# Performance work log

Hardware: AMD Instinct MI355X
Metric: run time of the kernel (lower is better)

Reference implementation:

```python
import math
import jax
import jax.numpy as jnp
from jax import lax
import numpy as np


D_MODEL = 1024
BATCH = 2
SEQ = 16384
DEPTH = 2

GRID_W = 64
CTX_LEN = 256
BRANCH_W = D_MODEL // 2
N_BRANCH = 3
EPS = 1e-6
GLA_HEADS = 4
GLA_DV = BRANCH_W // GLA_HEADS
GLA_DK = GLA_DV // 2
GLA_KW = GLA_HEADS * GLA_DK
GLA_VW = GLA_HEADS * GLA_DV
GLA_RANK = 16
GLA_GATE_NORM = 16.0
GLA_CHUNK = 64
ATTN_HD = 64
ATTN_HEADS = BRANCH_W // ATTN_HD
ATTN_KV_HEADS = ATTN_HEADS // 4
ATTN_GROUP = ATTN_HEADS // ATTN_KV_HEADS
ATTN_QW = ATTN_HEADS * ATTN_HD
ATTN_KVW = ATTN_KV_HEADS * ATTN_HD
Q_BLOCK = 128
ROPE_THETA = 10000.0
HY_W = BRANCH_W
HY_ORDER = 2
HY_EMB = 33
HY_BANDS = (HY_EMB - 1) // 2
HY_FFN = 64
HY_SHORT = 3
HY_MOD_SHIFT = 0.05
HY_DECAY_SHORT_PCT = 0.3
HY_DECAY_LONG_PCT = 1.5
HY_DECAY_TARGET = 1e-2
N_FILT = 2 * HY_ORDER * HY_W
SPLITS = (GLA_KW, GLA_KW, GLA_VW, GLA_VW, GLA_RANK, GLA_RANK,
          ATTN_QW, ATTN_KVW, ATTN_KVW, ATTN_QW,
          (HY_ORDER + 1) * HY_W, HY_W,
          N_BRANCH * D_MODEL)
N_IN = sum(SPLITS)


def rms_norm(a):
    af = a.astype(jnp.float32)
    return (af * lax.rsqrt(jnp.mean(af * af, axis=-1, keepdims=True) + EPS)).astype(a.dtype)


def heads(a, n):
    return a.reshape(a.shape[:-1] + (n, a.shape[-1] // n))


def rev(a):
    return a[:, ::-1]


def split_proj(p):
    idx = [int(i) for i in np.cumsum(SPLITS)[:-1]]
    return jnp.split(p, idx, axis=-1)


def axial_rope_angles(L):
    t = jnp.arange(L)
    row = (t // GRID_W).astype(jnp.float32)
    col = (t % GRID_W).astype(jnp.float32)
    half = ATTN_HD // 2
    inv = ROPE_THETA ** (-jnp.arange(0, half, 2, dtype=jnp.float32) / half)
    return jnp.concatenate([row[:, None] * inv, col[:, None] * inv], axis=-1)


def apply_rope(a, ang):
    af = a.astype(jnp.float32).reshape(a.shape[:-1] + (ATTN_HD // 2, 2))
    cos = jnp.cos(ang)[None, :, None, :]
    sin = jnp.sin(ang)[None, :, None, :]
    a0, a1 = af[..., 0], af[..., 1]
    out = jnp.stack([a0 * cos - a1 * sin, a0 * sin + a1 * cos], axis=-1)
    return out.reshape(a.shape).astype(a.dtype)


def gla_decays(af, ab, wa_f, ba_f, wa_b, ba_b):
    gf = jax.nn.log_sigmoid((af @ wa_f + ba_f).astype(jnp.float32)) / GLA_GATE_NORM
    gb = jax.nn.log_sigmoid((ab @ wa_b + ba_b).astype(jnp.float32)) / GLA_GATE_NORM
    return heads(gf, GLA_HEADS), heads(gb, GLA_HEADS)


def gla_scan(q, k, v, g, s0):
    b_, L, H, _ = q.shape
    dv = v.shape[-1]
    nc = L // GLA_CHUNK

    def chunks(a):
        return a.reshape(b_, nc, GLA_CHUNK, H, a.shape[-1]).transpose(1, 0, 3, 2, 4)

    mask = jnp.tril(jnp.ones((GLA_CHUNK, GLA_CHUNK), dtype=bool))[:, :, None]

    def step(s, inp):
        qc, kc, vc, gc = inp
        bcum = jnp.cumsum(gc, axis=2)
        blast = bcum[:, :, -1:, :]
        diff = bcum[:, :, :, None, :] - bcum[:, :, None, :, :]
        decay = jnp.exp(jnp.where(mask, diff, -jnp.inf))
        att = jnp.einsum('bhid,bhjd,bhijd->bhij', qc, kc, decay)
        o = (jnp.einsum('bhij,bhjv->bhiv', att, vc)
             + jnp.einsum('bhid,bhdv->bhiv', qc * jnp.exp(bcum), s))
        s_new = (jnp.exp(blast[:, :, 0, :])[..., None] * s
                 + jnp.einsum('bhjd,bhjv->bhdv', kc * jnp.exp(blast - bcum), vc))
        return s_new, o

    s_fin, o = lax.scan(step, s0, (chunks(q), chunks(k), chunks(v), chunks(g)))
    o = o.transpose(1, 0, 3, 2, 4).reshape(b_, L, H, dv)
    return o, s_fin


def gla_final_state(k, v, g):
    bcum = jnp.cumsum(g, axis=1)
    w = jnp.exp(bcum[:, -1:] - bcum)
    return jnp.einsum('blhd,blhv->bhdv', k * w, v)


def gla_out(o, norm_w, z):
    o = rms_norm(o) * norm_w.astype(jnp.float32)
    return o.reshape(o.shape[:2] + (GLA_VW,)).astype(z.dtype) * jax.nn.silu(z)


def attend(qg, keys, vals):
    s = jnp.einsum('bqgrd,bkgd->bgrqk', qg, keys).astype(jnp.float32) * (ATTN_HD ** -0.5)
    p = jax.nn.softmax(s, axis=-1).astype(vals.dtype)
    return jnp.einsum('bgrqk,bkgd->bqgrd', p, vals)


def attn_latent(q, k, v, k_ctx, v_ctx):
    b_, L = q.shape[0], q.shape[1]
    nb = L // Q_BLOCK
    keys = jnp.concatenate([k, k_ctx], axis=1)
    vals = jnp.concatenate([v, v_ctx], axis=1)
    qb = q.reshape(b_, nb, Q_BLOCK, ATTN_KV_HEADS, ATTN_GROUP, ATTN_HD).transpose(1, 0, 2, 3, 4, 5)
    o = lax.map(lambda qblk: attend(qblk, keys, vals), qb)
    return o.transpose(1, 0, 2, 3, 4, 5).reshape(b_, L, ATTN_QW)


def qk_norm(a, gain):
    return rms_norm(a) * gain


def short_conv(u, w, bias):
    L = u.shape[1]
    pad = HY_SHORT // 2
    up = jnp.pad(u, ((0, 0), (pad, pad), (0, 0)))
    out = bias
    for i in range(HY_SHORT):
        out = out + up[:, i:i + L] * w[i]
    return out


def hyena_filters(L, f1_w, f1_b, f1_freq, f2_w, f2_b, f2_freq, f3_w):
    f32 = jnp.float32
    t = jnp.linspace(0.0, 1.0, L, dtype=f32)[:, None]
    w = 2.0 * math.pi * jnp.arange(L, dtype=f32)[:, None] / L
    fr = jnp.linspace(1e-4, HY_BANDS - 1, HY_BANDS, dtype=f32)[None]
    emb = jnp.concatenate([t, jnp.cos(fr * w), -jnp.sin(fr * w)], axis=-1)
    h = jnp.sin(f1_freq.astype(f32) * (emb @ f1_w.astype(f32) + f1_b.astype(f32)))
    h = jnp.sin(f2_freq.astype(f32) * (h @ f2_w.astype(f32) + f2_b.astype(f32)))
    h = h @ f3_w.astype(f32)
    deltas = jnp.abs(jnp.linspace(math.log(HY_DECAY_TARGET) / HY_DECAY_SHORT_PCT,
                                  math.log(HY_DECAY_TARGET) / HY_DECAY_LONG_PCT, N_FILT, dtype=f32))
    h = h * (jnp.exp(-t * deltas) + HY_MOD_SHIFT)
    h = h / jnp.sum(jnp.abs(h), axis=0, keepdims=True)
    return h.reshape(L, HY_ORDER, 2, HY_W)


def bidir_long_conv(z, hf, hb):
    L = z.shape[1]
    filt = jnp.concatenate([hf, jnp.zeros_like(hf[:1]), hb[:0:-1]], axis=0)
    ff = jnp.fft.rfft(filt, axis=0)
    zf = jnp.fft.rfft(z, n=2 * L, axis=1)
    return jnp.fft.irfft(zf * ff[None], n=2 * L, axis=1)[:, :L]


def hyena_mix(u, conv_w, conv_b, f1_w, f1_b, f1_freq, f2_w, f2_b, f2_freq, f3_w, skip):
    L = u.shape[1]
    u = short_conv(u, conv_w, conv_b)
    v, x1, x2 = jnp.split(u, HY_ORDER + 1, axis=-1)
    h = hyena_filters(L, f1_w, f1_b, f1_freq, f2_w, f2_b, f2_freq, f3_w)
    z = v.astype(jnp.float32)
    for o, gt in enumerate((x1, x2)):
        z = gt.astype(jnp.float32) * (bidir_long_conv(z, h[:, o, 0], h[:, o, 1])
                                      + skip[o].astype(jnp.float32) * z)
    return z.astype(u.dtype)


def merge_branches(y_gla, y_attn, y_hy, mg, w_g, w_a, w_h, w_o):
    m = jax.nn.sigmoid(mg.astype(jnp.float32)).astype(y_gla.dtype)
    m_g, m_a, m_h = jnp.split(m, N_BRANCH, axis=-1)
    y = m_g * (y_gla @ w_g) + m_a * (y_attn @ w_a) + m_h * (y_hy @ w_h)
    return y @ w_o


def setup_inputs(seed: int = 0) -> dict:
    key = jax.random.key(seed)
    ks = jax.random.split(key, 32)
    f32 = jnp.float32
    D = D_MODEL

    def nrm(k, shape, scale):
        return scale * jax.random.normal(k, shape, f32)

    return {
        'x': nrm(ks[0], (BATCH, SEQ, D), 1.0),
        'c': nrm(ks[1], (BATCH, D), 1.0),
        'ctx': nrm(ks[2], (BATCH, CTX_LEN, D), 1.0),
        'c_ctx': nrm(ks[3], (D,), 1.0),
        'w_ada': nrm(ks[4], (DEPTH, D, 3 * D), 0.5 * D ** -0.5),
        'b_ada': nrm(ks[5], (DEPTH, 3 * D), 0.02),
        'w_in': nrm(ks[6], (DEPTH, D, N_IN), D ** -0.5),
        'gla_wa_f': nrm(ks[7], (DEPTH, GLA_RANK, GLA_KW), GLA_RANK ** -0.5),
        'gla_ba_f': nrm(ks[8], (DEPTH, GLA_KW), 0.1),
        'gla_wa_b': nrm(ks[9], (DEPTH, GLA_RANK, GLA_KW), GLA_RANK ** -0.5),
        'gla_ba_b': nrm(ks[10], (DEPTH, GLA_KW), 0.1),
        'gla_norm': 1.0 + nrm(ks[11], (DEPTH, GLA_DV), 0.02),
        'attn_qnorm': 1.0 + nrm(ks[12], (DEPTH, ATTN_HD), 0.02),
        'attn_knorm': 1.0 + nrm(ks[13], (DEPTH, ATTN_HD), 0.02),
        'hy_conv_w': nrm(ks[14], (DEPTH, HY_SHORT, (HY_ORDER + 1) * HY_W), HY_SHORT ** -0.5),
        'hy_conv_b': nrm(ks[15], (DEPTH, (HY_ORDER + 1) * HY_W), 0.02),
        'hy_f1_w': nrm(ks[16], (DEPTH, HY_EMB, HY_FFN), HY_EMB ** -0.5),
        'hy_f1_b': nrm(ks[17], (DEPTH, HY_FFN), 0.1),
        'hy_f1_freq': 1.0 + nrm(ks[18], (DEPTH, HY_FFN), 0.02),
        'hy_f2_w': nrm(ks[19], (DEPTH, HY_FFN, HY_FFN), HY_FFN ** -0.5),
        'hy_f2_b': nrm(ks[20], (DEPTH, HY_FFN), 0.1),
        'hy_f2_freq': 1.0 + nrm(ks[21], (DEPTH, HY_FFN), 0.02),
        'hy_f3_w': nrm(ks[22], (DEPTH, HY_FFN, N_FILT), HY_FFN ** -0.5),
        'hy_skip': nrm(ks[23], (DEPTH, HY_ORDER, HY_W), 0.5),
        'w_br_gla': nrm(ks[24], (DEPTH, BRANCH_W, D), BRANCH_W ** -0.5),
        'w_br_attn': nrm(ks[25], (DEPTH, BRANCH_W, D), BRANCH_W ** -0.5),
        'w_br_hy': nrm(ks[26], (DEPTH, BRANCH_W, D), BRANCH_W ** -0.5),
        'w_out': nrm(ks[27], (DEPTH, D, D), D ** -0.5),
        'final_norm': 1.0 + nrm(ks[28], (D,), 0.02),
    }


def reference(x, c, ctx, c_ctx, w_ada, b_ada, w_in, gla_wa_f, gla_ba_f, gla_wa_b, gla_ba_b,
              gla_norm, attn_qnorm, attn_knorm, hy_conv_w, hy_conv_b, hy_f1_w, hy_f1_b,
              hy_f1_freq, hy_f2_w, hy_f2_b, hy_f2_freq, hy_f3_w, hy_skip, w_br_gla, w_br_attn,
              w_br_hy, w_out, final_norm):
    b_ = x.shape[0]
    L = x.shape[1]
    Lc = ctx.shape[1]
    ang = axial_rope_angles(L)
    s_lat = jax.nn.silu(c)
    s_ctx = jax.nn.silu(c_ctx)
    zero_state = jnp.zeros((b_, GLA_HEADS, GLA_DK, GLA_DV), jnp.float32)
    gla_scale = GLA_DK ** -0.5

    for l in range(DEPTH):
        need_ctx = l < DEPTH - 1
        shift, scale, gate = jnp.split(s_lat @ w_ada[l] + b_ada[l], 3, axis=-1)
        shift_c, scale_c, gate_c = jnp.split(s_ctx @ w_ada[l] + b_ada[l], 3, axis=-1)
# ... rest of the reference not shown
```

## Files before the change

### kernel.hip

```cpp
#include <hip/hip_runtime.h>
#include <hip/hip_cooperative_groups.h>
#include <cstdio>
namespace cg = cooperative_groups;

typedef unsigned short u16;
typedef __attribute__((ext_vector_type(8))) short bf16x8;
typedef __attribute__((ext_vector_type(16))) float f32x16;
typedef __attribute__((ext_vector_type(4))) unsigned u32x4;
typedef __attribute__((ext_vector_type(2))) unsigned u32x2;
#define DI __device__ __forceinline__
#define MFMA(a, b, c) __builtin_amdgcn_mfma_f32_32x32x16_bf16((a), (b), (c), 0, 0, 0)

#ifndef MULTI_LAUNCH
#define MULTI_LAUNCH 0
#endif

constexpr int D = 1024, NBATCH = 2, L = 16384, LC = 256, TB = L + LC, R = NBATCH * TB;
constexpr int NIN = 7968;
constexpr int NP = 2208;
constexpr int NCH = 2688;
constexpr int PC_GQ = 0, PC_GK = 256, PC_GZ = 512, PC_AF = 1024, PC_AQ = 1056, PC_AK = 1568, PC_AZ = 1696;
constexpr int CH_YU = 0, CH_YZ = 1536, CH_GV = 2048, CH_AV = 2560;
constexpr int NCK = 260;
constexpr float EPS = 1e-6f;
// ... 52 lines not shown
  u.z = pack2(x[8 * s + 4], x[8 * s + 5]); u.w = pack2(x[8 * s + 6], x[8 * s + 7]);
  return __builtin_bit_cast(bf16x8, u);
}
DI bf16x8 ld2x64(const u16* p0, const u16* p1) {
  u32x2 a = *(const u32x2*)p0, b = *(const u32x2*)p1;
  u32x4 u; u.x = a.x; u.y = a.y; u.z = b.x; u.w = b.y;
  return __builtin_bit_cast(bf16x8, u);
}
DI float2 cmul(float2 a, float2 b) { return make_float2(a.x * b.x - a.y * b.y, a.x * b.y + a.y * b.x); }
DI float2 cadd(float2 a, float2 b) { return make_float2(a.x + b.x, a.y + b.y); }
DI float2 csub(float2 a, float2 b) { return make_float2(a.x - b.x, a.y - b.y); }

DI const float* xrow_in(const Params& p, int layer, int row) {
  int b = row / TB, tk = row - b * TB;
  if (tk < LC) return (layer == 0 ? p.ctx : (const float*)(p.ws + OFF_CTX1)) + (size_t)(b * LC + tk) * D;
  return (layer == 0 ? p.x : (const float*)p.out) + (size_t)(b * L + tk - LC) * D;
}
DI float* xrow_out(const Params& p, int row) {
  int b = row / TB, tk = row - b * TB;
  if (tk < LC) return (float*)(p.ws + OFF_CTX1) + (size_t)(b * LC + tk) * D;
  return p.out + (size_t)(b * L + tk - LC) * D;
}
DI const float* pk(const Params& p, int off) { return (const float*)(p.ws + OFF_PK) + off; }
DI int modvec_of(int row) { int b = row / TB, tk = row - b * TB; return tk < LC ? 2 : b; }

struct ALoadN {
  const u16* A; int lda;
  template <int BM> DI void fetch(u32x4 (&r)[BM / 64], int k0, int tid) const {
#pragma unroll
    for (int i = 0; i < BM / 64; ++i) { int q = tid + NT * i; r[i] = *(const u32x4*)(A + (size_t)(q >> 3) * lda + k0 + (q & 7) * 8); }
  }
  template <int BM> DI void commit(const u32x4 (&r)[BM / 64], u16* As, int tid) const {
#pragma unroll
    for (int i = 0; i < BM / 64; ++i) { int q = tid + NT * i; *(u32x4*)(As + (q >> 3) * LDT + (q & 7) * 8) = r[i]; }
  }
};
struct ALoadT {
  const u16* A; size_t chs;
  template <int BM> DI void fetch(u32x4 (&r)[BM / 64], int k0, int tid) const {
#pragma unroll
    for (int i = 0; i < 2; ++i) { int q = tid + NT * i; r[i] = *(const u32x4*)(A + (size_t)(k0 + (q >> 4)) * chs + (q & 15) * 8); }
  }
  template <int BM> DI void commit(const u32x4 (&r)[BM / 64], u16* As, int tid) const {
#pragma unroll
    for (int i = 0; i < 2; ++i) {
      int q = tid + NT * i; int ch = q >> 4, t0 = (q & 15) * 8;
      unsigned w[4] = {r[i].x, r[i].y, r[i].z, r[i].w};
#pragma unroll
      for (int e = 0; e < 4; ++e) { As[(t0 + 2 * e) * LDT + ch] = (u16)(w[e] & 0xffffu); As[(t0 + 2 * e + 1) * LDT + ch] = (u16)(w[e] >> 16); }
    }
  }
};

template <int BM, class AL, int KSU = 4>
DI void gemm_tile(const AL& al, const u16* __restrict__ Bt, int ldb, int K, char* smem, f32x16 (&acc)[BM / 128][2]) {
  u16* As = (u16*)smem;
  u16* Bs = As + 2 * BM * LDT;
  const int tid = threadIdx.x, lane = tid & 63, wid = tid >> 6, r = lane & 31, h = lane >> 5;
  const int wm = wid & 3, wn = wid >> 2;
  u32x4 ra[BM / 64], rb[2];
  const int KT = K >> 6;
  al.template fetch<BM>(ra, 0, tid);
#pragma unroll
  for (int i = 0; i < 2; ++i) { int q = tid + NT * i; rb[i] = *(const u32x4*)(Bt + (size_t)(q >> 3) * ldb + (q & 7) * 8); }
  __syncthreads();
  al.template commit<BM>(ra, As, tid);
#pragma unroll
  for (int i = 0; i < 2; ++i) { int q = tid + NT * i; *(u32x4*)(Bs + (q >> 3) * LDT + (q & 7) * 8) = rb[i]; }
  __syncthreads();
  for (int kt = 0; kt < KT; ++kt) {
    const int cur = kt & 1;
    if (kt + 1 < KT) {
      al.template fetch<BM>(ra, (kt + 1) * 64, tid);
#pragma unroll
      for (int i = 0; i < 2; ++i) { int q = tid + NT * i; rb[i] = *(const u32x4*)(Bt + (size_t)(q >> 3) * ldb + (kt + 1) * 64 + (q & 7) * 8); }
    }
    const u16* Ac = As + cur * BM * LDT;
    const u16* Bc = Bs + cur * 128 * LDT;
#pragma unroll KSU
    for (int ks = 0; ks < 4; ++ks) {
      bf16x8 a[BM / 128], b[2];
#pragma unroll
      for (int i = 0; i < BM / 128; ++i) a[i] = *(const bf16x8*)(Ac + (wm * (BM / 4) + i * 32 + r) * LDT + ks * 16 + h * 8);
#pragma unroll
      for (int j = 0; j < 2; ++j) b[j] = *(const bf16x8*)(Bc + (wn * 64 + j * 32 + r) * LDT + ks * 16 + h * 8);
#pragma unroll
      for (int i = 0; i < BM / 128; ++i)
#pragma unroll
        for (int j = 0; j < 2; ++j) acc[i][j] = MFMA(a[i], b[j], acc[i][j]);
    }
    if (kt + 1 < KT) {
      al.template commit<BM>(ra, As + (cur ^ 1) * BM * LDT, tid);
#pragma unroll
      for (int i = 0; i < 2; ++i) { int q = tid + NT * i; *(u32x4*)(Bs + (cur ^ 1) * 128 * LDT + (q >> 3) * LDT + (q & 7) * 8) = rb[i]; }
    }
    __syncthreads();
  }
}

DI void phase0(const Params& p, char* smem) {
  const int tid = threadIdx.x, lane = tid & 63, wid = tid >> 6, bid = blockIdx.x, nb = gridDim.x;
  float* sm = (float*)smem;
  {
    float* PKW = (float*)(p.ws + OFF_PK);
    const int gt = bid * NT + tid, gn = nb * NT;
#define PKCP(src, off, cnt) for (int i = gt; i < (cnt); i += gn) PKW[(off) + i] = (src)[i];
    PKCP(p.wa_f, PK_WAF, 8192) PKCP(p.ba_f, PK_BAF, 512) PKCP(p.wa_b, PK_WAB, 8192) PKCP(p.ba_b, PK_BAB, 512)
    PKCP(p.gla_norm, PK_GN, 256) PKCP(p.qnorm, PK_QN, 128) PKCP(p.knorm, PK_KN, 128) PKCP(p.conv_w, PK_CW, 9216)
    PKCP(p.conv_b, PK_CB, 3072) PKCP(p.skip, PK_SK, 2048) PKCP(p.final_norm, PK_FN, 1024) PKCP(p.f3_w, PK_F3, 262144)
#undef PKCP
  }
  float* mod = (float*)(p.ws + OFF_MOD);
  for (int task = bid; task < 96; task += nb) {
    const int l = task / 48, cb = task % 48, col = cb * 64 + lane;
    const float* W = p.w_ada + (size_t)l * 1024 * 3072;
    float a0 = 0.f, a1 = 0.f, a2 = 0.f;
#pragma unroll 8
    for (int k = wid * 128; k < wid * 128 + 128; ++k) {
      float wv = W[(size_t)k * 3072 + col];
      a0 += silu_f(p.c[k]) * wv; a1 += silu_f(p.c[1024 + k]) * wv; a2 += silu_f(p.c_ctx[k]) * wv;
    }
    __syncthreads();
    sm[(wid * 3 + 0) * 64 + lane] = a0; sm[(wid * 3 + 1) * 64 + lane] = a1; sm[(wid * 3 + 2) * 64 + lane] = a2;
    __syncthreads();
    if (tid < 192) {
      int v = tid >> 6; float s = p.b_ada[l * 3072 + col];
      for (int w = 0; w < 8; ++w) s += sm[(w * 3 + v) * 64 + lane];
      mod[(l * 3 + v) * 3072 + col] = s;
    }
    __syncthreads();
  }
  for (int it = bid; it < (2 * TB) / 8; it += nb) {
    const int gr = it * 8 + wid, l = gr / TB, rr = gr - l * TB;
    const bool lat = rr < L; const int t = lat ? rr : rr - L; const int Lq = lat ? L : LC;
    float* em = sm + wid * 104; float* h1 = em + 40;
    __syncthreads();
    if (lane < 33) {
      float v;
      if (lane == 0) v = (float)t / (float)(Lq - 1);
      else {
        int bi = (lane - 1) & 15; float fr = 1e-4f + (float)bi * ((15.f - 1e-4f) / 15.f);
        float w = 6.283185307179586f * (float)t / (float)Lq;
        v = (lane <= 16) ? cosf(fr * w) : -sinf(fr * w);
      }
      em[lane] = v;
    }
    __syncthreads();
    {
// ... 15 lines not shown
    constexpr int T_IN = 16 * 249, T_BR = 8 * 32, T_OUT = 16 * 32, T_LAYER = T_IN + 3 * T_BR + T_OUT;
    float* tile = sm;
    for (int task = bid; task < 2 * T_LAYER; task += nb) {
      const int l = task / T_LAYER; int tt = task - l * T_LAYER;
      const float* src; u16* dst; int K, N, kt, ntile;
      char* wt = p.ws + OFF_WT + (size_t)l * WT_LAYER;
      if (tt < T_IN) { src = p.w_in + (size_t)l * 1024 * NIN; dst = (u16*)wt; K = 1024; N = NIN; kt = tt / 249; ntile = tt % 249; }
      else if (tt < T_IN + 3 * T_BR) {
        tt -= T_IN; int br = tt / T_BR; tt -= br * T_BR;
        src = (br == 0 ? p.w_g : (br == 1 ? p.w_a : p.w_h)) + (size_t)l * 512 * 1024; dst = (u16*)(wt + WT_IN + br * WT_BR);
        K = 512; N = 1024; kt = tt / 32; ntile = tt % 32;
      } else { tt -= T_IN + 3 * T_BR; src = p.w_o + (size_t)l * 1024 * 1024; dst = (u16*)(wt + WT_IN + 3 * WT_BR); K = 1024; N = 1024; kt = tt / 32; ntile = tt % 32; }
      const int k0 = kt * 64, n0 = ntile * 32;
#pragma unroll
      for (int i = 0; i < 4; ++i) { int kk = (tid >> 5) + 16 * i, nn = tid & 31; tile[kk * 33 + nn] = src[(size_t)(k0 + kk) * N + n0 + nn]; }
      __syncthreads();
#pragma unroll
      for (int i = 0; i < 4; ++i) { int nn = (tid >> 6) + 8 * i, kk = tid & 63; dst[(size_t)(n0 + nn) * K + k0 + kk] = f2bf(tile[kk * 33 + nn]); }
      __syncthreads();
    }
  }
}

DI void phase_norm(const Params& p, int l) {
  const int tid = threadIdx.x, lane = tid & 63, wid = tid >> 6;
  const float* mod = (const float*)(p.ws + OFF_MOD);
  u16* H = (u16*)(p.ws + OFF_H);
  for (int row = blockIdx.x * 8 + wid; row < R; row += gridDim.x * 8) {
    const float* src = xrow_in(p, l, row);
    const float* mv = mod + (l * 3 + modvec_of(row)) * 3072;
    float4 xv[4]; float ss = 0.f;
#pragma unroll
    for (int i = 0; i < 4; ++i) { xv[i] = *(const float4*)(src + (i * 64 + lane) * 4); ss += xv[i].x * xv[i].x + xv[i].y * xv[i].y + xv[i].z * xv[i].z + xv[i].w * xv[i].w; }
    ss = wave_sum(ss);
    const float rs = rsqrtf(ss * (1.f / 1024.f) + EPS);
#pragma unroll
    for (int i = 0; i < 4; ++i) {
      const int col = (i * 64 + lane) * 4;
      float4 sh = *(const float4*)(mv + col), sc = *(const float4*)(mv + 1024 + col);
      u32x2 o;
      o.x = pack2(xv[i].x * rs * (1.f + sc.x) + sh.x, xv[i].y * rs * (1.f + sc.y) + sh.y);
      o.y = pack2(xv[i].z * rs * (1.f + sc.z) + sh.z, xv[i].w * rs * (1.f + sc.w) + sh.w);
      *(u32x2*)(H + (size_t)row * 1024 + col) = o;
    }
  }
}

DI void phase_proj(const Params& p, int l, char* smem) {
  const int tid = threadIdx.x, lane = tid & 63, wid = tid >> 6, r = lane & 31, h = lane >> 5, wm = wid & 3, wn = wid >> 2;
  const u16* H = (const u16*)(p.ws + OFF_H);
  const u16* WT = (const u16*)(p.ws + OFF_WT + (size_t)l * WT_LAYER);
  u16* P = (u16*)(p.ws + OFF_P);
  u16* CT = (u16*)(p.ws + OFF_CT);
  for (int t = blockIdx.x; t < 130 * 39; t += gridDim.x) {
    const int mt = t / 39, nt = t - mt * 39, m0 = mt * 256, n0 = nt * 128;
    f32x16 acc[2][2];
#pragma unroll
    for (int i = 0; i < 2; ++i) for (int j = 0; j < 2; ++j) acc[i][j] = zero16();
    ALoadN al{H + (size_t)m0 * 1024, 1024};
    gemm_tile<256>(al, WT + (size_t)n0 * 1024, 1024, 1024, smem, acc);
    const int b = m0 / TB, tk0 = m0 - b * TB;
#pragma unroll
    for (int j = 0; j < 2; ++j) {
      const int cb = n0 + wn * 64 + j * 32;
      if (cb >= 4896) continue;
      bool chan; int cm;
      if (cb < 512) { chan = false; cm = cb; }
      else if (cb < 1024) { chan = true; cm = CH_GV + cb - 512; }
      else if (cb < 2208) { chan = false; cm = cb - 512; }
      else if (cb < 2336) { chan = true; cm = CH_AV + cb - 2208; }
      else if (cb < 2848) { chan = false; cm = cb - 640; }
      else { chan = true; cm = cb - 2848; }
#pragma unroll
      for (int i = 0; i < 2; ++i) {
        const int rbase = wm * 64 + i * 32;
        if (!chan) {
#pragma unroll
          for (int reg = 0; reg < 16; ++reg) P[(size_t)(m0 + rbase + crow(reg, h)) * NP + cm + r] = f2bf(acc[i][j][reg]);
        } else {
#pragma unroll
          for (int g = 0; g < 4; ++g) {
            u32x2 o; o.x = pack2(acc[i][j][4 * g], acc[i][j][4 * g + 1]); o.y = pack2(acc[i][j][4 * g + 2], acc[i][j][4 * g + 3]);
            *(u32x2*)(CT + ((size_t)(cm + r) * 2 + b) * TB + tk0 + rbase + 8 * g + 4 * h) = o;
          }
        }
      }
    }
  }
}

DI void attn_prep(const Params& p, int l, int dry) {
  const int tid = threadIdx.x, lane = tid & 63, wid = tid >> 6;
  u16* P = (u16*)(p.ws + OFF_P);
  const float gq = pk(p, PK_QN)[l * 64 + lane], gk = pk(p, PK_KN)[l * 64 + lane];
  for (int row = blockIdx.x * 8 + wid; row < R; row += gridDim.x * 8) {
    u16* Pr = P + (size_t)row * NP;
    const int b = row / TB, tk = row - b * TB;
    float cs = 1.f, sn = 0.f;
    if (tk >= LC) {
      const int t = tk - LC, pi = lane >> 1;
      const float pos = (pi < 16) ? (float)(t >> 6) : (float)(t & 63);
      const float inv = powf(10000.f, -(float)(2 * (pi & 15)) / 32.f);
      sincosf(pos * inv, &sn, &cs);
    }
#pragma unroll
    for (int hd = 0; hd < 10; ++hd) {
      const int col = (hd < 8) ? PC_AQ + hd * 64 + lane : PC_AK + (hd - 8) * 64 + lane;
      float v = bf2f(Pr[col]);
      const float ss = wave_sum(v * v);
      v = v * rsqrtf(ss * (1.f / 64.f) + EPS) * (hd < 8 ? gq : gk);
      const float pv = __shfl_xor(v, 1);
      float o = (lane & 1) ? (pv * sn + v * cs) : (v * cs - pv * sn);
      if (hd < 8) o *= 0.125f * 1.4426950408889634f;
// ... 23 lines not shown
  }
}
DI void fft_inv(float2* X, int tid) {
#pragma unroll 1
  for (int h1 = 1; h1 <= 4096; h1 <<= 2) {
    const float inv4 = 0.25f / (float)h1;
#pragma unroll 2
    for (int i = 0; i < 8; ++i) {
      const int g = tid + NT * i, jp = g & (h1 - 1), base = ((g - jp) << 2) + jp;
      float2 e0 = X[base], e1 = X[base + h1], e2 = X[base + 2 * h1], e3 = X[base + 3 * h1];
      const float fr = (float)jp * inv4;
      const float2 V = make_float2(__builtin_amdgcn_cosf(fr), __builtin_amdgcn_sinf(fr));
      const float2 Wc = cmul(V, V);
      float2 t1 = cmul(e1, Wc), t3 = cmul(e3, Wc);
      float2 a0 = cadd(e0, t1), a1 = csub(e0, t1), a2 = cadd(e2, t3), a3 = csub(e2, t3);
      float2 u2 = cmul(a2, V), u3 = cmul(a3, V);
      u3 = make_float2(-u3.y, u3.x);
      X[base] = cadd(a0, u2); X[base + 2 * h1] = csub(a0, u2);
      X[base + h1] = cadd(a1, u3); X[base + 3 * h1] = csub(a1, u3);
    }
    __syncthreads();
  }
}
DI float sconv_at(const u16* src, int t, int len, float w0, float w1, float w2, float bb) {
  float ym = t > 0 ? bf2f(src[t - 1]) : 0.f, y0 = bf2f(src[t]), yp = t < len - 1 ? bf2f(src[t + 1]) : 0.f;
  return bb + w0 * ym + w1 * y0 + w2 * yp;
}
DI float hy_delta(int col) {
  const float A0 = -4.605170185988091f / 0.3f, A1 = -4.605170185988091f / 1.5f;
  return fabsf(A0 + (A1 - A0) * ((float)col / 2047.f));
}

DI void hyena_latent_task(const Params& p, int l, int c, char* smem, int dry) {
  float2* X = (float2*)smem;
  float* red = (float*)(smem + 131072);
  const int tid = threadIdx.x, lane = tid & 63, wid = tid >> 6;
  u16* CT = (u16*)(p.ws + OFF_CT);
  float2* FE = (float2*)(p.ws + OFF_FS + (size_t)blockIdx.x * 262144);
  float2* FO = FE + 16384;
  const float* h2T = (const float*)(p.ws + OFF_H2T) + (size_t)l * 64 * L;
  const float* f3w = pk(p, PK_F3) + (size_t)l * 64 * 2048;
  const float* cw = pk(p, PK_CW) + (size_t)l * 3 * 1536;
  const float* cbv = pk(p, PK_CB) + (size_t)l * 1536;
  const float vw0 = cw[c], vw1 = cw[1536 + c], vw2 = cw[3072 + c], vbb = cbv[c];
  const u16* v0 = CT + ((size_t)(CH_YU + c) * 2 + 0) * TB + LC;
  const u16* v1 = CT + ((size_t)(CH_YU + c) * 2 + 1) * TB + LC;
  u16* z10 = CT + ((size_t)(CH_YU + 512 + c) * 2 + 0) * TB + LC;
  u16* z11 = CT + ((size_t)(CH_YU + 512 + c) * 2 + 1) * TB + LC;
#pragma unroll 1
  for (int o = 0; o < 2; ++o) {
    const int cf = o * 1024 + c, cbk = cf + 512;
    float sf = 0.f, sb = 0.f;
    __syncthreads();
#pragma unroll 1
    for (int half = 0; half < 2; ++half) {
      float af[16], ab[16];
#pragma unroll
      for (int i = 0; i < 16; ++i) { af[i] = 0.f; ab[i] = 0.f; }
#pragma unroll 1
      for (int j = 0; j < 64; ++j) {
        const float wf = f3w[j * 2048 + cf], wb = f3w[j * 2048 + cbk];
        const float* hrow = h2T + (size_t)j * L + tid + half * 16 * NT;
#pragma unroll
        for (int i = 0; i < 16; ++i) { const float hv = hrow[NT * i]; af[i] += hv * wf; ab[i] += hv * wb; }
      }
      const float df = hy_delta(cf), db = hy_delta(cbk);
#pragma unroll
      for (int i = 0; i < 16; ++i) {
        const int t = tid + NT * (i + half * 16); const float tt = (float)t / (float)(L - 1);
        const float vf = af[i] * (__expf(-tt * df) + 0.05f), vb = ab[i] * (__expf(-tt * db) + 0.05f);
        sf += fabsf(vf); sb += fabsf(vb);
        X[t].x = vf;
        if (t >= 1) X[L - t].y = vb; else X[0].y = 0.f;
      }
    }
    sf = wave_sum(sf); sb = wave_sum(sb);
    if (lane == 0) { red[wid] = sf; red[8 + wid] = sb; }
    __syncthreads();
    float nf = 0.f, nbk = 0.f;
#pragma unroll
    for (int w = 0; w < 8; ++w) { nf += red[w]; nbk += red[8 + w]; }
    const float inv_f = 1.f / nf, inv_b = 1.f / nbk;
#pragma unroll 4
    for (int i = 0; i < 32; ++i) { const int n = tid + NT * i; const float2 s = X[n]; FO[n] = s; X[n] = make_float2(s.x * inv_f + s.y * inv_b, 0.f); }
    __syncthreads();
    fft_fwd(X, tid);
#pragma unroll 4
    for (int i = 0; i < 32; ++i) { const int n = tid + NT * i; FE[n] = X[n]; }
    __syncthreads();
#pragma unroll 4
    for (int i = 0; i < 32; ++i) {
      const int n = tid + NT * i; const float2 s = FO[n]; const float dd = s.x * inv_f - s.y * inv_b; const float fr = (float)n * (1.f / 32768.f);
      X[n] = make_float2(dd * __builtin_amdgcn_cosf(fr), -dd * __builtin_amdgcn_sinf(fr));
    }
    __syncthreads();
    fft_fwd(X, tid);
#pragma unroll 4
    for (int i = 0; i < 32; ++i) { const int n = tid + NT * i; FO[n] = X[n]; }
    __syncthreads();
#pragma unroll 4
    for (int i = 0; i < 32; ++i) {
      const int n = tid + NT * i;
      float2 zz;
      if (o == 0) { zz.x = sconv_at(v0, n, L, vw0, vw1, vw2, vbb); zz.y = sconv_at(v1, n, L, vw0, vw1, vw2, vbb); }
      else { zz.x = bf2f(z10[n]); zz.y = bf2f(z11[n]); }
      X[n] = zz;
    }
    __syncthreads();
    fft_fwd(X, tid);
#pragma unroll 4
    for (int i = 0; i < 32; ++i) { const int n = tid + NT * i; X[n] = cmul(X[n], FE[n]); }
    __syncthreads();
    fft_inv(X, tid);
#pragma unroll 4
    for (int i = 0; i < 32; ++i) { const int n = tid + NT * i; FE[n] = X[n]; }
    __syncthreads();
#pragma unroll 4
    for (int i = 0; i < 32; ++i) {
      const int n = tid + NT * i; const float fr = (float)n * (1.f / 32768.f);
      float2 zz;
      if (o == 0) { zz.x = sconv_at(v0, n, L, vw0, vw1, vw2, vbb); zz.y = sconv_at(v1, n, L, vw0, vw1, vw2, vbb); }
      else { zz.x = bf2f(z10[n]); zz.y = bf2f(z11[n]); }
      X[n] = cmul(zz, make_float2(__builtin_amdgcn_cosf(fr), -__builtin_amdgcn_sinf(fr)));
    }
    __syncthreads();
    fft_fwd(X, tid);
#pragma unroll 4
    for (int i = 0; i < 32; ++i) { const int n = tid + NT * i; X[n] = cmul(X[n], FO[n]); }
    __syncthreads();
    fft_inv(X, tid);
    {
      const int gch = CH_YU + 512 * (o + 1) + c;
      const float w0 = cw[gch], w1 = cw[1536 + gch], w2 = cw[3072 + gch], bb = cbv[gch];
      const u16* s0 = CT + ((size_t)gch * 2 + 0) * TB + LC;
      const u16* s1 = CT + ((size_t)gch * 2 + 1) * TB + LC;
      const float sk = pk(p, PK_SK)[(l * 2 + o) * 512 + c];
#pragma unroll 4
      for (int i = 0; i < 32; ++i) {
        const int n = tid + NT * i; const float fr = (float)n * (1.f / 32768.f);
        const float2 wb = cmul(X[n], make_float2(__builtin_amdgcn_cosf(fr), __builtin_amdgcn_sinf(fr)));
        const float2 A = FE[n];
        const float yr = (A.x + wb.x) * (1.f / 32768.f), yi = (A.y + wb.y) * (1.f / 32768.f);
        const float g0 = sconv_at(s0, n, L, w0, w1, w2, bb), g1 = sconv_at(s1, n, L, w0, w1, w2, bb);
        float2 zz;
        if (o == 0) { zz.x = sconv_at(v0, n, L, vw0, vw1, vw2, vbb); zz.y = sconv_at(v1, n, L, vw0, vw1, vw2, vbb); }
        else { zz.x = bf2f(z10[n]); zz.y = bf2f(z11[n]); }
        X[n] = make_float2(g0 * (yr + sk * zz.x), g1 * (yi + sk * zz.y));
      }
    }
    __syncthreads();
    if (o == 0) {
#pragma unroll 4
      for (int i = 0; i < 32; ++i) { const int n = tid + NT * i; const float2 zz = X[n]; if (!dry) { z10[n] = f2bf(zz.x); z11[n] = f2bf(zz.y); } }
    } else {
      u16* d0 = CT + ((size_t)(CH_YZ + c) * 2 + 0) * TB + LC;
      u16* d1 = CT + ((size_t)(CH_YZ + c) * 2 + 1) * TB + LC;
#pragma unroll 4
      for (int i = 0; i < 32; ++i) {
        const int n = tid + NT * i; const float2 zz = X[n];
        const u16 q0 = f2bf(zz.x * silu_f(bf2f(d0[n]))), q1 = f2bf(zz.y * silu_f(bf2f(d1[n])));
        if (!dry) { d0[n] = q0; d1[n] = q1; }
      }
    }
    __syncthreads();
  }
}

DI void hyena_ctx_task(const Params& p, int l, int c, char* smem, int dry) {
  float* filt = (float*)smem;
  float* zs = filt + 1024;
  float* nrm = zs + 1024;
  const int tid = threadIdx.x, lane = tid & 63, wid = tid >> 6, t = tid & 255, hb = tid >> 8;
  u16* CT = (u16*)(p.ws + OFF_CT);
  const float* h2c = (const float*)(p.ws + OFF_H2C) + (size_t)l * 256 * 64;
  const float* f3w = pk(p, PK_F3) + (size_t)l * 64 * 2048;
  const float* cw = pk(p, PK_CW) + (size_t)l * 3 * 1536;
  const float* cbv = pk(p, PK_CB) + (size_t)l * 1536;
  __syncthreads();
  {
    const int cf = hb * 1024 + c, cbk = cf + 512;
    float a_f = 0.f, a_b = 0.f;
    for (int j = 0; j < 64; ++j) { const float hv = h2c[t * 64 + j]; a_f += hv * f3w[j * 2048 + cf]; a_b += hv * f3w[j * 2048 + cbk]; }
    const float tt = (float)t / 255.f;
    filt[(hb * 2 + 0) * 256 + t] = a_f * (__expf(-tt * hy_delta(cf)) + 0.05f);
    filt[(hb * 2 + 1) * 256 + t] = a_b * (__expf(-tt * hy_delta(cbk)) + 0.05f);
    const u16* src = CT + ((size_t)(CH_YU + c) * 2 + hb) * TB;
    zs[hb * 256 + t] = sconv_at(src, t, LC, cw[c], cw[1536 + c], cw[3072 + c], cbv[c]);
  }
  __syncthreads();
  if (wid < 4) {
    float s = 0.f;
    for (int k = 0; k < 4; ++k) s += fabsf(filt[wid * 256 + lane + 64 * k]);
    s = wave_sum(s);
    if (lane == 0) nrm[wid] = s;
  }
  __syncthreads();
  const int b = hb;
  for (int o = 0; o < 2; ++o) {
    const float inf_ = 1.f / nrm[o * 2], inb_ = 1.f / nrm[o * 2 + 1];
    const float* hf = filt + (o * 2) * 256; const float* hbk = filt + (o * 2 + 1) * 256;
    const float* zc = zs + (o & 1) * 512 + b * 256;
    float accf = 0.f, accb = 0.f;
    for (int s = 0; s <= t; ++s) accf += hf[t - s] * zc[s];
    for (int s = t + 1; s < 256; ++s) accb += hbk[s - t] * zc[s];
    const int gch = CH_YU + 512 * (o + 1) + c;
    const float gate = sconv_at(CT + ((size_t)gch * 2 + b) * TB, t, LC, cw[gch], cw[1536 + gch], cw[3072 + gch], cbv[gch]);
    const float zn = gate * (accf * inf_ + accb * inb_ + pk(p, PK_SK)[(l * 2 + o) * 512 + c] * zc[t]);
    zs[((o + 1) & 1) * 512 + b * 256 + t] = zn;
    __syncthreads();
  }
  {
    u16* d = CT + ((size_t)(CH_YZ + c) * 2 + b) * TB;
    const u16 q0 = f2bf(zs[b * 256 + t] * silu_f(bf2f(d[t])));
    if (!dry) d[t] = q0;
// ... 281 lines not shown
      mx = fmaxf(mx, __shfl_xor(mx, 32));
      const float mn = fmaxf(m, mx);
      const float alpha = exp2f(m - mn);
      m = mn;
      float rsum = 0.f;
#pragma unroll
      for (int kk = 0; kk < 2; ++kk)
#pragma unroll
        for (int i = 0; i < 16; ++i) { const float pv = exp2f(st[kk][i] - mn); st[kk][i] = pv; rsum += pv; }
      lsum = lsum * alpha + rsum;
#pragma unroll
      for (int mt = 0; mt < 2; ++mt)
#pragma unroll
        for (int i = 0; i < 16; ++i) O[mt][i] *= alpha;
#pragma unroll
      for (int kk = 0; kk < 2; ++kk)
#pragma unroll
        for (int s = 0; s < 2; ++s) {
          const bf16x8 pb = pack8(st[kk], s);
#pragma unroll
          for (int mt = 0; mt < 2; ++mt) {
            const u16* vp = Vc + (mt * 32 + r) * LDT + kk * 32 + 16 * s + 4 * h;
            O[mt] = MFMA(ld2x64(vp, vp + 8), pb, O[mt]);
          }
        }
      if (kt + 1 < ntiles) { *(u32x4*)(Ks + (cur ^ 1) * 64 * LDT + lr * LDT + lc) = rk; *(u32x4*)(Vs + (cur ^ 1) * 64 * LDT + lr * LDT + lc) = rv; }
      __syncthreads();
    }
  }
  lsum += __shfl_xor(lsum, 32);
  const float inv = 1.f / lsum;
  u16* op = P + qrow * NP + PC_AQ + hq * 64 + 4 * h;
  const u16* zp = P + qrow * NP + PC_AZ + hq * 64 + 4 * h;
#pragma unroll
  for (int mt = 0; mt < 2; ++mt)
#pragma unroll
    for (int gg = 0; gg < 4; ++gg) {
      const u32x2 zz = *(const u32x2*)(zp + mt * 32 + 8 * gg);
      u32x2 out;
      out.x = pack2(O[mt][4 * gg] * inv * silu_f(bflo(zz.x)), O[mt][4 * gg + 1] * inv * silu_f(bfhi(zz.x)));
      out.y = pack2(O[mt][4 * gg + 2] * inv * silu_f(bflo(zz.y)), O[mt][4 * gg + 3] * inv * silu_f(bfhi(zz.y)));
      if (!dry) *(u32x2*)(op + mt * 32 + 8 * gg) = out;
    }
}

DI void merge_accum(f32x16 (&ysum)[2], const f32x16 (&am)[1][2], const f32x16 (&ab)[1][2]) {
#pragma unroll
  for (int j = 0; j < 2; ++j)
#pragma unroll
    for (int i = 0; i < 16; ++i) ysum[j][i] += ab[0][j][i] / (1.f + __expf(-am[0][j][i]));
}
DI void phase_merge(const Params& p, int l, char* smem) {
  const int tid = threadIdx.x, lane = tid & 63, wid = tid >> 6, r = lane & 31, h = lane >> 5, wm = wid & 3, wn = wid >> 2;
  for (int t = blockIdx.x; t < 260 * 8; t += gridDim.x) {
    const int mt = t >> 3, nt = t & 7, m0 = mt * 128, n0 = nt * 128;
    const int b = m0 / TB, tk0 = m0 - b * TB;
    if (l == 1 && tk0 < LC) continue;
    const u16* H = (const u16*)(p.ws + OFF_H) + (size_t)m0 * 1024;
    const u16* WM = (const u16*)(p.ws + OFF_WT + (size_t)l * WT_LAYER) + (size_t)(4896 + n0) * 1024;
    const u16* WBR = (const u16*)(p.ws + OFF_WT + (size_t)l * WT_LAYER + WT_IN) + (size_t)n0 * 512;
    f32x16 ysum[2] = {zero16(), zero16()};
#pragma unroll 1
    for (int br = 0; br < 2; ++br) {
      f32x16 am[1][2] = {{zero16(), zero16()}};
      ALoadN ah{H, 1024};
      gemm_tile<128, ALoadN, 1>(ah, WM + (size_t)br * 1024 * 1024, 1024, 1024, smem, am);
      f32x16 ab[1][2] = {{zero16(), zero16()}};
      ALoadN ay{(const u16*)(p.ws + OFF_P) + (size_t)m0 * NP + (br == 0 ? PC_GZ : PC_AQ), NP};
      gemm_tile<128, ALoadN, 1>(ay, WBR + (size_t)br * 1024 * 512, 512, 512, smem, ab);
      merge_accum(ysum, am, ab);
    }
    {
      f32x16 am[1][2] = {{zero16(), zero16()}};
      ALoadN ah{H, 1024};
      gemm_tile<128, ALoadN, 1>(ah, WM + (size_t)2 * 1024 * 1024, 1024, 1024, smem, am);
      f32x16 ab[1][2] = {{zero16(), zero16()}};
      ALoadT ay{(const u16*)(p.ws + OFF_CT) + ((size_t)CH_YZ * 2 + b) * TB + tk0, (size_t)2 * TB};
      gemm_tile<128, ALoadT, 1>(ay, WBR + (size_t)2 * 1024 * 512, 512, 512, smem, ab);
      merge_accum(ysum, am, ab);
    }
    u16* Y = (u16*)(p.ws + OFF_Y) + (size_t)(m0 + wm * 32 + 4 * h) * 1024 + n0 + wn * 64 + r;
#pragma unroll
    for (int j = 0; j < 2; ++j)
#pragma unroll
      for (int reg = 0; reg < 16; ++reg) Y[(size_t)((reg & 3) + 8 * (reg >> 2)) * 1024 + j * 32] = f2bf(ysum[j][reg]);
  }
}

DI void phase_out(const Params& p, int l, char* smem) {
  const int tid = threadIdx.x, lane = tid & 63, wid = tid >> 6, r = lane & 31, h = lane >> 5, wm = wid & 3, wn = wid >> 2;
  const u16* Y = (const u16*)(p.ws + OFF_Y);
  const u16* WO = (const u16*)(p.ws + OFF_WT + (size_t)l * WT_LAYER + WT_IN + 3 * WT_BR);
  const float* mod = (const float*)(p.ws + OFF_MOD);
  for (int t = blockIdx.x; t < 260 * 8; t += gridDim.x) {
    const int mt = t >> 3, nt = t & 7, m0 = mt * 128, n0 = nt * 128;
    const int b = m0 / TB, tk0 = m0 - b * TB;
    if (l == 1 && tk0 < LC) continue;
    f32x16 acc[1][2] = {{zero16(), zero16()}};
    ALoadN ay{Y + (size_t)m0 * 1024, 1024};
    gemm_tile<128>(ay, WO + (size_t)n0 * 1024, 1024, 1024, smem, acc);
    const float* gv = mod + (l * 3 + (tk0 < LC ? 2 : b)) * 3072 + 2048;
    const float* xin = xrow_in(p, l, m0);
    float* xout = xrow_out(p, m0);
#pragma unroll
    for (int j = 0; j < 2; ++j) {
      const int col = n0 + wn * 64 + j * 32 + r;
      const float gate = gv[col];
#pragma unroll
      for (int reg = 0; reg < 16; ++reg) {
        const size_t off = (size_t)(wm * 32 + crow(reg, h)) * D + col;
        xout[off] = xin[off] + gate * acc[0][j][reg];
      }
    }
  }
}

DI void phase_final(const Params& p) {
  const int tid = threadIdx.x, lane = tid & 63, wid = tid >> 6;
  for (int row = blockIdx.x * 8 + wid; row < NBATCH * L; row += gridDim.x * 8) {
    float* src = p.out + (size_t)row * D;
    float4 xv[4]; float ss = 0.f;
#pragma unroll
    for (int i = 0; i < 4; ++i) { xv[i] = *(const float4*)(src + (i * 64 + lane) * 4); ss += xv[i].x * xv[i].x + xv[i].y * xv[i].y + xv[i].z * xv[i].z + xv[i].w * xv[i].w; }
    ss = wave_sum(ss);
    const float rs = rsqrtf(ss * (1.f / 1024.f) + EPS);
#pragma unroll
    for (int i = 0; i < 4; ++i) {
      const int col = (i * 64 + lane) * 4;
      const float4 fw = *(const float4*)(pk(p, PK_FN) + col);
      *(float4*)(src + col) = make_float4(xv[i].x * rs * fw.x, xv[i].y * rs * fw.y, xv[i].z * rs * fw.z, xv[i].w * rs * fw.w);
    }
  }
}

DI void run_phase(const Params& p, int ph, char* smem, int dry = 0) {
  const int bid = blockIdx.x, nb = gridDim.x;
  if (ph == 0) { phase0(p, smem); return; }
  if (ph == 17) { phase_final(p); return; }
  const int l = (ph - 1) >> 3, s = (ph - 1) & 7;
  switch (s) {
    case 0: phase_norm(p, l); break;
    case 1: phase_proj(p, l, smem); break;
    case 2: {
      attn_prep(p, l, dry);
      if (l == 0) for (int c = bid; c < 512; c += nb) hyena_ctx_task(p, l, c, smem, dry);
      for (int c = bid; c < 512; c += nb) hyena_latent_task(p, l, c, smem, dry);
    } break;
    case 3: for (int t = bid; t < 16 * NCK; t += nb) gla_g1_task(p, l, t / NCK, t % NCK, smem); break;
    case 4: gla_g2(p, dry); break;
    case 5: {
      for (int it = bid; it < 1024; it += nb) { const int b = it >> 9, g = (it >> 8) & 1, qb = it & 255; attn_item(p, l, b, g, LC + qb * 64, NCK, smem, dry); }
      if (l == 0) for (int it = bid; it < 16; it += nb) { const int b = it >> 3, g = (it >> 2) & 1, qb = it & 3; attn_item(p, l, b, g, qb * 64, 4, smem, dry); }
      const int c0 = (l == 0) ? 0 : 4, per = NCK - c0;
// ... 79 lines not shown
```

Baseline: 9.270 ms.

## Deepen GEMM prefetch pipeline, remap tiles per XCD, widen hyena loop unrolling

The shared GEMM tile routine becomes a two-stage register-prefetch pipeline with a compile-time K, fully unrolled and issuing global loads two k-steps ahead of the LDS commit. Projection, merge and output GEMM phases remap tile indices so each XCD (blockIdx & 7) works on a distinct set of M rows, aiming to improve L2 reuse of activations. The Hyena FFT phase raises loop unroll factors and batches the gate loads ahead of the stores. A PROBE_FFT debug hook is also added but is off by default. The extra in-flight registers and full unrolling may raise register pressure and lower occupancy.

```diff
diff --git a/kernel.hip b/kernel.hip
--- a/kernel.hip
+++ b/kernel.hip
@@ -128,48 +128,58 @@
   }
 };
 
-template <int BM, class AL, int KSU = 4>
-DI void gemm_tile(const AL& al, const u16* __restrict__ Bt, int ldb, int K, char* smem, f32x16 (&acc)[BM / 128][2]) {
-  u16* As = (u16*)smem;
-  u16* Bs = As + 2 * BM * LDT;
+template <int BM, int KSU>
+DI void gemm_compute(const u16* Ac, const u16* Bc, int wm, int wn, int r, int h, f32x16 (&acc)[BM / 128][2]) {
+#pragma unroll KSU
+  for (int ks = 0; ks < 4; ++ks) {
+    bf16x8 a[BM / 128], b[2];
+#pragma unroll
+    for (int i = 0; i < BM / 128; ++i) a[i] = *(const bf16x8*)(Ac + (wm * (BM / 4) + i * 32 + r) * LDT + ks * 16 + h * 8);
+#pragma unroll
+    for (int j = 0; j < 2; ++j) b[j] = *(const bf16x8*)(Bc + (wn * 64 + j * 32 + r) * LDT + ks * 16 + h * 8);
+#pragma unroll
+    for (int i = 0; i < BM / 128; ++i)
+#pragma unroll
+      for (int j = 0; j < 2; ++j) acc[i][j] = MFMA(a[i], b[j], acc[i][j]);
+  }
+}
+DI void fetch_b(u32x4 (&rb)[2], const u16* Bt, int ldb, int k0, int tid) {
+#pragma unroll
+  for (int i = 0; i < 2; ++i) { int q = tid + NT * i; rb[i] = *(const u32x4*)(Bt + (size_t)(q >> 3) * ldb + k0 + (q & 7) * 8); }
+}
+DI void commit_b(const u32x4 (&rb)[2], u16* Bs, int tid) {
+#pragma unroll
+  for (int i = 0; i < 2; ++i) { int q = tid + NT * i; *(u32x4*)(Bs + (q >> 3) * LDT + (q & 7) * 8) = rb[i]; }
+}
+template <int BM, class AL, int KSU = 4, int K = 1024>
+DI void gemm_tile(const AL& al, const u16* __restrict__ Bt, int ldb, char* smem, f32x16 (&acc)[BM / 128][2]) {
+  u16* As0 = (u16*)smem;
+  u16* As1 = As0 + BM * LDT;
+  u16* Bs0 = As0 + 2 * BM * LDT;
+  u16* Bs1 = Bs0 + 128 * LDT;
   const int tid = threadIdx.x, lane = tid & 63, wid = tid >> 6, r = lane & 31, h = lane >> 5;
   const int wm = wid & 3, wn = wid >> 2;
-  u32x4 ra[BM / 64], rb[2];
-  const int KT = K >> 6;
-  al.template fetch<BM>(ra, 0, tid);
-#pragma unroll
-  for (int i = 0; i < 2; ++i) { int q = tid + NT * i; rb[i] = *(const u32x4*)(Bt + (size_t)(q >> 3) * ldb + (q & 7) * 8); }
-  __syncthreads();
-  al.template commit<BM>(ra, As, tid);
-#pragma unroll
-  for (int i = 0; i < 2; ++i) { int q = tid + NT * i; *(u32x4*)(Bs + (q >> 3) * LDT + (q & 7) * 8) = rb[i]; }
-  __syncthreads();
-  for (int kt = 0; kt < KT; ++kt) {
-    const int cur = kt & 1;
-    if (kt + 1 < KT) {
-      al.template fetch<BM>(ra, (kt + 1) * 64, tid);
-#pragma unroll
-      for (int i = 0; i < 2; ++i) { int q = tid + NT * i; rb[i] = *(const u32x4*)(Bt + (size_t)(q >> 3) * ldb + (kt + 1) * 64 + (q & 7) * 8); }
-    }
-    const u16* Ac = As + cur * BM * LDT;
-    const u16* Bc = Bs + cur * 128 * LDT;
-#pragma unroll KSU
-    for (int ks = 0; ks < 4; ++ks) {
-      bf16x8 a[BM / 128], b[2];
-#pragma unroll
-      for (int i = 0; i < BM / 128; ++i) a[i] = *(const bf16x8*)(Ac + (wm * (BM / 4) + i * 32 + r) * LDT + ks * 16 + h * 8);
-#pragma unroll
-      for (int j = 0; j < 2; ++j) b[j] = *(const bf16x8*)(Bc + (wn * 64 + j * 32 + r) * LDT + ks * 16 + h * 8);
-#pragma unroll
-      for (int i = 0; i < BM / 128; ++i)
-#pragma unroll
-        for (int j = 0; j < 2; ++j) acc[i][j] = MFMA(a[i], b[j], acc[i][j]);
-    }
-    if (kt + 1 < KT) {
-      al.template commit<BM>(ra, As + (cur ^ 1) * BM * LDT, tid);
-#pragma unroll
-      for (int i = 0; i < 2; ++i) { int q = tid + NT * i; *(u32x4*)(Bs + (cur ^ 1) * 128 * LDT + (q >> 3) * LDT + (q & 7) * 8) = rb[i]; }
-    }
+  u32x4 ra0[BM / 64], rb0[2], ra1[BM / 64], rb1[2];
+  constexpr int KT = K >> 6;
+  al.template fetch<BM>(ra0, 0, tid); fetch_b(rb0, Bt, ldb, 0, tid); asm volatile("" ::: "memory");
+  al.template fetch<BM>(ra1, 64, tid); fetch_b(rb1, Bt, ldb, 64, tid); asm volatile("" ::: "memory");
+  __syncthreads();
+  al.template commit<BM>(ra0, As0, tid); commit_b(rb0, Bs0, tid);
+  __syncthreads();
+  if (KT > 2) { al.template fetch<BM>(ra0, 128, tid); fetch_b(rb0, Bt, ldb, 128, tid); asm volatile("" ::: "memory"); }
+#pragma unroll
+  for (int kt = 0; kt < KT; kt += 2) {
+    al.template commit<BM>(ra1, As1, tid); commit_b(rb1, Bs1, tid);
+    asm volatile("" ::: "memory");
+    if (kt + 3 < KT) { al.template fetch<BM>(ra1, (kt + 3) * 64, tid); fetch_b(rb1, Bt, ldb, (kt + 3) * 64, tid); asm volatile("" ::: "memory"); }
+    gemm_compute<BM, KSU>(As0, Bs0, wm, wn, r, h, acc);
+    __syncthreads();
+    if (kt + 2 < KT) {
+      al.template commit<BM>(ra0, As0, tid); commit_b(rb0, Bs0, tid);
+      asm volatile("" ::: "memory");
+    }
+    if (kt + 4 < KT) { al.template fetch<BM>(ra0, (kt + 4) * 64, tid); fetch_b(rb0, Bt, ldb, (kt + 4) * 64, tid); asm volatile("" ::: "memory"); }
+    gemm_compute<BM, KSU>(As1, Bs1, wm, wn, r, h, acc);
     __syncthreads();
   }
 }
@@ -291,13 +301,16 @@
   const u16* WT = (const u16*)(p.ws + OFF_WT + (size_t)l * WT_LAYER);
   u16* P = (u16*)(p.ws + OFF_P);
   u16* CT = (u16*)(p.ws + OFF_CT);
-  for (int t = blockIdx.x; t < 130 * 39; t += gridDim.x) {
-    const int mt = t / 39, nt = t - mt * 39, m0 = mt * 256, n0 = nt * 128;
+  const int xcd = blockIdx.x & 7, nloc = gridDim.x >> 3;
+  for (int q = blockIdx.x >> 3; q < 5 * 156; q += nloc) {
+    const int g = q / 156, rem = q - g * 156, nt = rem >> 2, mt = (g * 4 + (rem & 3)) * 8 + xcd;
+    if (mt >= 130) continue;
+    const int m0 = mt * 256, n0 = nt * 128;
     f32x16 acc[2][2];
 #pragma unroll
     for (int i = 0; i < 2; ++i) for (int j = 0; j < 2; ++j) acc[i][j] = zero16();
     ALoadN al{H + (size_t)m0 * 1024, 1024};
-    gemm_tile<256>(al, WT + (size_t)n0 * 1024, 1024, 1024, smem, acc);
+    gemm_tile<256, ALoadN, 4, 1024>(al, WT + (size_t)n0 * 1024, 1024, smem, acc);
     const int b = m0 / TB, tk0 = m0 - b * TB;
 #pragma unroll
     for (int j = 0; j < 2; ++j) {
@@ -427,6 +440,9 @@
     const int cf = o * 1024 + c, cbk = cf + 512;
     float sf = 0.f, sb = 0.f;
     __syncthreads();
+#ifdef PROBE_FFT
+    fft_fwd(X, tid); fft_inv(X, tid);
+#endif
 #pragma unroll 1
     for (int half = 0; half < 2; ++half) {
       float af[16], ab[16];
@@ -456,24 +472,24 @@
 #pragma unroll
     for (int w = 0; w < 8; ++w) { nf += red[w]; nbk += red[8 + w]; }
     const float inv_f = 1.f / nf, inv_b = 1.f / nbk;
-#pragma unroll 4
+#pragma unroll 8
     for (int i = 0; i < 32; ++i) { const int n = tid + NT * i; const float2 s = X[n]; FO[n] = s; X[n] = make_float2(s.x * inv_f + s.y * inv_b, 0.f); }
     __syncthreads();
     fft_fwd(X, tid);
-#pragma unroll 4
+#pragma unroll 8
     for (int i = 0; i < 32; ++i) { const int n = tid + NT * i; FE[n] = X[n]; }
     __syncthreads();
-#pragma unroll 4
+#pragma unroll 8
     for (int i = 0; i < 32; ++i) {
       const int n = tid + NT * i; const float2 s = FO[n]; const float dd = s.x * inv_f - s.y * inv_b; const float fr = (float)n * (1.f / 32768.f);
       X[n] = make_float2(dd * __builtin_amdgcn_cosf(fr), -dd * __builtin_amdgcn_sinf(fr));
     }
     __syncthreads();
     fft_fwd(X, tid);
-#pragma unroll 4
+#pragma unroll 8
     for (int i = 0; i < 32; ++i) { const int n = tid + NT * i; FO[n] = X[n]; }
     __syncthreads();
-#pragma unroll 4
+#pragma unroll 8
     for (int i = 0; i < 32; ++i) {
       const int n = tid + NT * i;
       float2 zz;
@@ -483,14 +499,14 @@
     }
     __syncthreads();
     fft_fwd(X, tid);
-#pragma unroll 4
+#pragma unroll 8
     for (int i = 0; i < 32; ++i) { const int n = tid + NT * i; X[n] = cmul(X[n], FE[n]); }
     __syncthreads();
     fft_inv(X, tid);
-#pragma unroll 4
+#pragma unroll 8
     for (int i = 0; i < 32; ++i) { const int n = tid + NT * i; FE[n] = X[n]; }
     __syncthreads();
-#pragma unroll 4
+#pragma unroll 8
     for (int i = 0; i < 32; ++i) {
       const int n = tid + NT * i; const float fr = (float)n * (1.f / 32768.f);
       float2 zz;
@@ -500,7 +516,7 @@
     }
     __syncthreads();
     fft_fwd(X, tid);
-#pragma unroll 4
+#pragma unroll 8
     for (int i = 0; i < 32; ++i) { const int n = tid + NT * i; X[n] = cmul(X[n], FO[n]); }
     __syncthreads();
     fft_inv(X, tid);
@@ -510,7 +526,7 @@
       const u16* s0 = CT + ((size_t)gch * 2 + 0) * TB + LC;
       const u16* s1 = CT + ((size_t)gch * 2 + 1) * TB + LC;
       const float sk = pk(p, PK_SK)[(l * 2 + o) * 512 + c];
-#pragma unroll 4
+#pragma unroll 8
       for (int i = 0; i < 32; ++i) {
         const int n = tid + NT * i; const float fr = (float)n * (1.f / 32768.f);
         const float2 wb = cmul(X[n], make_float2(__builtin_amdgcn_cosf(fr), __builtin_amdgcn_sinf(fr)));
@@ -525,16 +541,22 @@
     }
     __syncthreads();
     if (o == 0) {
-#pragma unroll 4
+#pragma unroll 8
       for (int i = 0; i < 32; ++i) { const int n = tid + NT * i; const float2 zz = X[n]; if (!dry) { z10[n] = f2bf(zz.x); z11[n] = f2bf(zz.y); } }
     } else {
       u16* d0 = CT + ((size_t)(CH_YZ + c) * 2 + 0) * TB + LC;
       u16* d1 = CT + ((size_t)(CH_YZ + c) * 2 + 1) * TB + LC;
-#pragma unroll 4
-      for (int i = 0; i < 32; ++i) {
-        const int n = tid + NT * i; const float2 zz = X[n];
-        const u16 q0 = f2bf(zz.x * silu_f(bf2f(d0[n]))), q1 = f2bf(zz.y * silu_f(bf2f(d1[n])));
-        if (!dry) { d0[n] = q0; d1[n] = q1; }
+#pragma unroll 1
+      for (int ib = 0; ib < 32; ib += 8) {
+        u16 g0[8], g1[8];
+#pragma unroll
+        for (int i = 0; i < 8; ++i) { const int n = tid + NT * (ib + i); g0[i] = d0[n]; g1[i] = d1[n]; }
+#pragma unroll
+        for (int i = 0; i < 8; ++i) {
+          const int n = tid + NT * (ib + i); const float2 zz = X[n];
+          const u16 q0 = f2bf(zz.x * silu_f(bf2f(g0[i]))), q1 = f2bf(zz.y * silu_f(bf2f(g1[i])));
+          if (!dry) { d0[n] = q0; d1[n] = q1; }
+        }
       }
     }
     __syncthreads();
@@ -922,8 +944,10 @@
 }
 DI void phase_merge(const Params& p, int l, char* smem) {
   const int tid = threadIdx.x, lane = tid & 63, wid = tid >> 6, r = lane & 31, h = lane >> 5, wm = wid & 3, wn = wid >> 2;
-  for (int t = blockIdx.x; t < 260 * 8; t += gridDim.x) {
-    const int mt = t >> 3, nt = t & 7, m0 = mt * 128, n0 = nt * 128;
+  const int xcd = blockIdx.x & 7, nloc = gridDim.x >> 3;
+  for (int q = blockIdx.x >> 3; q < 33 * 8; q += nloc) {
+    const int mt = (q >> 3) * 8 + xcd, nt = q & 7, m0 = mt * 128, n0 = nt * 128;
+    if (mt >= 260) continue;
     const int b = m0 / TB, tk0 = m0 - b * TB;
     if (l == 1 && tk0 < LC) continue;
     const u16* H = (const u16*)(p.ws + OFF_H) + (size_t)m0 * 1024;
@@ -934,19 +958,19 @@
     for (int br = 0; br < 2; ++br) {
       f32x16 am[1][2] = {{zero16(), zero16()}};
       ALoadN ah{H, 1024};
-      gemm_tile<128, ALoadN, 1>(ah, WM + (size_t)br * 1024 * 1024, 1024, 1024, smem, am);
+      gemm_tile<128, ALoadN, 1, 1024>(ah, WM + (size_t)br * 1024 * 1024, 1024, smem, am);
       f32x16 ab[1][2] = {{zero16(), zero16()}};
       ALoadN ay{(const u16*)(p.ws + OFF_P) + (size_t)m0 * NP + (br == 0 ? PC_GZ : PC_AQ), NP};
-      gemm_tile<128, ALoadN, 1>(ay, WBR + (size_t)br * 1024 * 512, 512, 512, smem, ab);
+      gemm_tile<128, ALoadN, 1, 512>(ay, WBR + (size_t)br * 1024 * 512, 512, smem, ab);
       merge_accum(ysum, am, ab);
     }
     {
       f32x16 am[1][2] = {{zero16(), zero16()}};
       ALoadN ah{H, 1024};
-      gemm_tile<128, ALoadN, 1>(ah, WM + (size_t)2 * 1024 * 1024, 1024, 1024, smem, am);
+      gemm_tile<128, ALoadN, 1, 1024>(ah, WM + (size_t)2 * 1024 * 1024, 1024, smem, am);
       f32x16 ab[1][2] = {{zero16(), zero16()}};
       ALoadT ay{(const u16*)(p.ws + OFF_CT) + ((size_t)CH_YZ * 2 + b) * TB + tk0, (size_t)2 * TB};
-      gemm_tile<128, ALoadT, 1>(ay, WBR + (size_t)2 * 1024 * 512, 512, 512, smem, ab);
+      gemm_tile<128, ALoadT, 1, 512>(ay, WBR + (size_t)2 * 1024 * 512, 512, smem, ab);
       merge_accum(ysum, am, ab);
     }
     u16* Y = (u16*)(p.ws + OFF_Y) + (size_t)(m0 + wm * 32 + 4 * h) * 1024 + n0 + wn * 64 + r;
@@ -962,13 +986,15 @@
   const u16* Y = (const u16*)(p.ws + OFF_Y);
   const u16* WO = (const u16*)(p.ws + OFF_WT + (size_t)l * WT_LAYER + WT_IN + 3 * WT_BR);
   const float* mod = (const float*)(p.ws + OFF_MOD);
-  for (int t = blockIdx.x; t < 260 * 8; t += gridDim.x) {
-    const int mt = t >> 3, nt = t & 7, m0 = mt * 128, n0 = nt * 128;
+  const int xcd = blockIdx.x & 7, nloc = gridDim.x >> 3;
+  for (int q = blockIdx.x >> 3; q < 33 * 8; q += nloc) {
+    const int mt = (q >> 3) * 8 + xcd, nt = q & 7, m0 = mt * 128, n0 = nt * 128;
+    if (mt >= 260) continue;
     const int b = m0 / TB, tk0 = m0 - b * TB;
     if (l == 1 && tk0 < LC) continue;
     f32x16 acc[1][2] = {{zero16(), zero16()}};
     ALoadN ay{Y + (size_t)m0 * 1024, 1024};
-    gemm_tile<128>(ay, WO + (size_t)n0 * 1024, 1024, 1024, smem, acc);
+    gemm_tile<128, ALoadN, 4, 1024>(ay, WO + (size_t)n0 * 1024, 1024, smem, acc);
     const float* gv = mod + (l * 3 + (tk0 < LC ? 2 : b)) * 3072 + 2048;
     const float* xin = xrow_in(p, l, m0);
     float* xout = xrow_out(p, m0);
```

Result: faster. 8.750 ms (-5.6%).
